# Kernel optimization log

Hardware: AMD Instinct MI355X
Metric: run time of the kernel (lower is better)

## Reference

```python
"""Hybrid parallel-branch backbone for a flow-matching generator over latent tokens.

Runs DEPTH layers of one trunk. Each layer is a single adaLN-modulated mixer sub-layer.
Three softmax token mixers run in parallel on the same normalised input:
  A: grouped-query attention with per-head QK RMS-norm and 2-D axial rotary positions,
  B: multi-head latent attention (low-rank compressed KV, decoupled 2-D rotary key),
  C: differential attention (difference of two softmax maps, learned lambda, per-head subln).
Each branch output is multiplied by its own SiLU gate path, projected to D_MODEL,
merged by per-channel sigmoid gates, and passed through one output projection.
Context tokens are an un-noised prefix that shares all layer weights, is modulated by
c_ctx, and reads only context keys; latent queries read all context keys plus all
latent keys in one softmax.

Inputs:  x (BATCH, SEQ, D_MODEL), c (BATCH, D_MODEL), ctx (BATCH, CTX_LEN, D_MODEL),
         c_ctx (D_MODEL,), per-layer parameters stacked on a leading DEPTH axis.
Output:  latent stream (BATCH, SEQ, D_MODEL).
"""
import math
import jax
import jax.numpy as jnp
from jax import lax
import numpy as np

D_MODEL = 2048
BATCH = 4
SEQ = 4096
DEPTH = 4

GRID_W = 64
CTX_LEN = 256
Q_BLOCK = 128
ROPE_THETA = 10000.0
EPS = 1e-6

HEAD_DIM = 128
BRANCH_WIDTH = 1024
N_BRANCHES = 3
GQA_HEADS = 8
GQA_KV_HEADS = 2
GQA_GROUP = GQA_HEADS // GQA_KV_HEADS
MLA_HEADS = 8
MLA_NOPE = 128
MLA_ROPE = 64
MLA_V = 128
MLA_KV_RANK = 512
DIFF_HEADS = 8
DIFF_QK = 64
DIFF_V = 128

IN_SIZES = (
    GQA_HEADS * HEAD_DIM,
    GQA_KV_HEADS * HEAD_DIM,
    GQA_KV_HEADS * HEAD_DIM,
    MLA_HEADS * (MLA_NOPE + MLA_ROPE),
    MLA_KV_RANK,
    MLA_ROPE,
    DIFF_HEADS * 2 * DIFF_QK,
    DIFF_HEADS * 2 * DIFF_QK,
    DIFF_HEADS * DIFF_V,
    N_BRANCHES * BRANCH_WIDTH,
    N_BRANCHES * D_MODEL,
)
IN_COLS = sum(IN_SIZES)


def rms_norm(x, w):
    x32 = x.astype(jnp.float32)
    y = x32 * lax.rsqrt(jnp.mean(jnp.square(x32), axis=-1, keepdims=True) + EPS)
    return (y * w.astype(jnp.float32)).astype(x.dtype)


def axial_rope_tables(pos_row, pos_col, rot_dim):
    axis_dim = rot_dim // 2
    inv_freq = ROPE_THETA ** (-jnp.arange(0, axis_dim, 2, dtype=jnp.float32) / axis_dim)
    ang_r = pos_row[:, None] * inv_freq
    ang_c = pos_col[:, None] * inv_freq
    ang = jnp.concatenate([ang_r, ang_r, ang_c, ang_c], axis=-1)
    return jnp.cos(ang), jnp.sin(ang)


def rotate_half(x):
    x1, x2 = jnp.split(x, 2, axis=-1)
    return jnp.concatenate([-x2, x1], axis=-1)


def apply_axial_rope(x, tab):
    cos, sin = tab
    shape = (cos.shape[0],) + (1,) * (x.ndim - 3) + (cos.shape[1],)
    cos = cos.reshape(shape).astype(x.dtype)
    sin = sin.reshape(shape).astype(x.dtype)
    xr, xc = jnp.split(x, 2, axis=-1)
    rot = jnp.concatenate([rotate_half(xr), rotate_half(xc)], axis=-1)
    return x * cos + rot * sin


def attn_probs(q, k):
    s = jnp.einsum('bqhgd,bkhd->bhgqk', q.astype(jnp.float32), k.astype(jnp.float32))
    return jax.nn.softmax(s * (q.shape[-1] ** -0.5), axis=-1)


def attn_apply(p, v):
    return jnp.einsum('bhgqk,bkhd->bqhgd', p.astype(v.dtype), v)


def sweep_query_blocks(fn, qs):
    b, n = qs[0].shape[:2]
    nblk = n // Q_BLOCK
    to_blocks = lambda a: jnp.moveaxis(a.reshape((b, nblk, Q_BLOCK) + a.shape[2:]), 1, 0)
    from_blocks = lambda a: jnp.moveaxis(a, 0, 1).reshape((b, n) + a.shape[3:])
    out = lax.map(fn, tuple(to_blocks(q) for q in qs))
    return jax.tree_util.tree_map(from_blocks, out)


def stream_qkv(h, p, tabs):
    b, n, _ = h.shape
    splits = [int(i) for i in np.cumsum(IN_SIZES)[:-1]]
    (gq, gk, gv, mq, mckv, mkr, dq, dk, dv, gate_in, merge_in) = jnp.split(h @ p['w_in'], splits, axis=-1)
    gq = rms_norm(gq.reshape(b, n, GQA_KV_HEADS, GQA_GROUP, HEAD_DIM), p['gqa_q_norm'])
    gk = rms_norm(gk.reshape(b, n, GQA_KV_HEADS, HEAD_DIM), p['gqa_k_norm'])
    gv = gv.reshape(b, n, GQA_KV_HEADS, HEAD_DIM)
    mq = mq.reshape(b, n, MLA_HEADS, 1, MLA_NOPE + MLA_ROPE)
    mq_nope = rms_norm(mq[..., :MLA_NOPE], p['mla_q_nope_norm'])
    mq_rope = rms_norm(mq[..., MLA_NOPE:], p['mla_q_rope_norm'])
    c_kv = rms_norm(mckv, p['mla_kv_norm'])
    mk_nope = rms_norm((c_kv @ p['mla_w_uk']).reshape(b, n, MLA_HEADS, MLA_NOPE), p['mla_k_nope_norm'])
    mv = (c_kv @ p['mla_w_uv']).reshape(b, n, MLA_HEADS, MLA_V)
    mk_rope = rms_norm(mkr, p['mla_k_rope_norm'])[:, :, None, :]
    dq = rms_norm(dq.reshape(b, n, DIFF_HEADS, 2, DIFF_QK), p['diff_q_norm'])
    dk = rms_norm(dk.reshape(b, n, DIFF_HEADS, 2, DIFF_QK), p['diff_k_norm'])
    dv = dv.reshape(b, n, DIFF_HEADS, DIFF_V)
    if tabs is not None:
        gq = apply_axial_rope(gq, tabs[HEAD_DIM])
        gk = apply_axial_rope(gk, tabs[HEAD_DIM])
        mq_rope = apply_axial_rope(mq_rope, tabs[MLA_ROPE])
        mk_rope = apply_axial_rope(mk_rope, tabs[MLA_ROPE])
        dq = apply_axial_rope(dq, tabs[DIFF_QK])
        dk = apply_axial_rope(dk, tabs[DIFF_QK])
    mq = jnp.concatenate([mq_nope, mq_rope], axis=-1)
    mk = jnp.concatenate([mk_nope, jnp.broadcast_to(mk_rope, (b, n, MLA_HEADS, MLA_ROPE))], axis=-1)
    queries = (gq, mq, dq[:, :, :, 0:1, :], dq[:, :, :, 1:2, :])
    kv = (gk, gv, mk, mv, dk[:, :, :, 0, :], dk[:, :, :, 1, :], dv)
    return queries, kv, gate_in, merge_in


def attend_all(queries, kv, lam):
    gq, mq, dq1, dq2 = queries
    gk, gv, mk, mv, dk1, dk2, dv = kv
    o_a = attn_apply(attn_probs(gq, gk), gv)
    o_b = attn_apply(attn_probs(mq, mk), mv)
    o_c = attn_apply(attn_probs(dq1, dk1) - lam * attn_probs(dq2, dk2), dv)
    return o_a, o_b, o_c


def merge_branches(outs, gate_in, merge_in, p, lam_init):
    o_a, o_b, o_c = outs
    b, n = gate_in.shape[:2]
    o_c = rms_norm(o_c.reshape(b, n, DIFF_HEADS, DIFF_V), p['diff_subln']) * (1.0 - lam_init)
    branches = (o_a.reshape(b, n, BRANCH_WIDTH), o_b.reshape(b, n, BRANCH_WIDTH), o_c.reshape(b, n, BRANCH_WIDTH))
    g = jnp.split(jax.nn.silu(gate_in), N_BRANCHES, axis=-1)
    m = jnp.split(jax.nn.sigmoid(merge_in + p['b_merge']), N_BRANCHES, axis=-1)
    y = (m[0] * ((branches[0] * g[0]) @ p['w_br_gqa'])
         + m[1] * ((branches[1] * g[1]) @ p['w_br_mla'])
         + m[2] * ((branches[2] * g[2]) @ p['w_br_diff']))
    return y @ p['w_out']


def setup_inputs(seed: int = 0) -> dict:
    key = jax.random.key(seed)
    ks = jax.random.split(key, 32)
    counter = iter(range(32))

    def nrm(shape, scale):
        return jax.random.normal(ks[next(counter)], shape, jnp.float32) * scale

    def gain(dim):
        return 1.0 + nrm((DEPTH, dim), 0.02)

    L = DEPTH
    return {
        'x': nrm((BATCH, SEQ, D_MODEL), 1.0),
        'c': nrm((BATCH, D_MODEL), 1.0),
        'ctx': nrm((BATCH, CTX_LEN, D_MODEL), 1.0),
        'c_ctx': nrm((D_MODEL,), 1.0),
        'norm_w': gain(D_MODEL),
        'w_ada': nrm((L, D_MODEL, 3 * D_MODEL), 0.5 * D_MODEL ** -0.5),
        'b_ada': nrm((L, 3 * D_MODEL), 0.01),
        'w_in': nrm((L, D_MODEL, IN_COLS), D_MODEL ** -0.5),
        'b_merge': nrm((L, N_BRANCHES * D_MODEL), 0.01),
        'gqa_q_norm': gain(HEAD_DIM),
        'gqa_k_norm': gain(HEAD_DIM),
        'mla_q_nope_norm': gain(MLA_NOPE),
        'mla_q_rope_norm': gain(MLA_ROPE),
        'mla_kv_norm': gain(MLA_KV_RANK),
        'mla_w_uk': nrm((L, MLA_KV_RANK, MLA_HEADS * MLA_NOPE), MLA_KV_RANK ** -0.5),
        'mla_w_uv': nrm((L, MLA_KV_RANK, MLA_HEADS * MLA_V), MLA_KV_RANK ** -0.5),
        'mla_k_nope_norm': gain(MLA_NOPE),
        'mla_k_rope_norm': gain(MLA_ROPE),
        'diff_q_norm': gain(DIFF_QK),
        'diff_k_norm': gain(DIFF_QK),
        'diff_lambda_q1': nrm((L, DIFF_QK), 0.1),
        'diff_lambda_k1': nrm((L, DIFF_QK), 0.1),
        'diff_lambda_q2': nrm((L, DIFF_QK), 0.1),
        'diff_lambda_k2': nrm((L, DIFF_QK), 0.1),
        'diff_subln': gain(DIFF_V),
        'w_br_gqa': nrm((L, BRANCH_WIDTH, D_MODEL), BRANCH_WIDTH ** -0.5),
        'w_br_mla': nrm((L, BRANCH_WIDTH, D_MODEL), BRANCH_WIDTH ** -0.5),
        'w_br_diff': nrm((L, BRANCH_WIDTH, D_MODEL), BRANCH_WIDTH ** -0.5),
        'w_out': nrm((L, D_MODEL, D_MODEL), D_MODEL ** -0.5),
    }


def reference(x, c, ctx, c_ctx, norm_w, w_ada, b_ada, w_in, b_merge,
              gqa_q_norm, gqa_k_norm,
              mla_q_nope_norm, mla_q_rope_norm, mla_kv_norm, mla_w_uk, mla_w_uv,
              mla_k_nope_norm, mla_k_rope_norm,
              diff_q_norm, diff_k_norm, diff_lambda_q1, diff_lambda_k1,
              diff_lambda_q2, diff_lambda_k2, diff_subln,
              w_br_gqa, w_br_mla, w_br_diff, w_out):
    n = x.shape[1]
    rows = n // GRID_W
    pos_row = jnp.repeat(jnp.arange(rows, dtype=jnp.float32), GRID_W)
    pos_col = jnp.tile(jnp.arange(GRID_W, dtype=jnp.float32), rows)
    tabs = {d: axial_rope_tables(pos_row, pos_col, d) for d in (HEAD_DIM, MLA_ROPE, DIFF_QK)}

    silu_c = jax.nn.silu(c)
    silu_cc = jax.nn.silu(c_ctx)
    for l in range(DEPTH):
        p = dict(
            w_in=w_in[l], b_merge=b_merge[l],
            gqa_q_norm=gqa_q_norm[l], gqa_k_norm=gqa_k_norm[l],
            mla_q_nope_norm=mla_q_nope_norm[l], mla_q_rope_norm=mla_q_rope_norm[l],
            mla_kv_norm=mla_kv_norm[l], mla_w_uk=mla_w_uk[l], mla_w_uv=mla_w_uv[l],
            mla_k_nope_norm=mla_k_nope_norm[l], mla_k_rope_norm=mla_k_rope_norm[l],
            diff_q_norm=diff_q_norm[l], diff_k_norm=diff_k_norm[l], diff_subln=diff_subln[l],
            w_br_gqa=w_br_gqa[l], w_br_mla=w_br_mla[l], w_br_diff=w_br_diff[l], w_out=w_out[l],
        )
        shift, scale, gate = jnp.split(silu_c @ w_ada[l] + b_ada[l], 3, axis=-1)
        shift_c, scale_c, gate_c = jnp.split(silu_cc @ w_ada[l] + b_ada[l], 3, axis=-1)
        h_lat = rms_norm(x, norm_w[l]) * (1.0 + scale[:, None, :]) + shift[:, None, :]
        h_ctx = rms_norm(ctx, norm_w[l]) * (1.0 + scale_c) + shift_c

        q_lat, kv_lat, gate_lat, merge_lat = stream_qkv(h_lat, p, tabs)
        q_ctx, kv_ctx, gate_ctx, merge_ctx = stream_qkv(h_ctx, p, None)

        lam_init = 0.8 - 0.6 * math.exp(-0.3 * l)
        lam = (jnp.exp(jnp.sum(diff_lambda_q1[l].astype(jnp.float32) * diff_lambda_k1[l].astype(jnp.float32)))
               - jnp.exp(jnp.sum(diff_lambda_q2[l].astype(jnp.float32) * diff_lambda_k2[l].astype(jnp.float32)))
               + lam_init)

        kv_all = tuple(jnp.concatenate([kc, kl], axis=1) for kc, kl in zip(kv_ctx, kv_lat))
        o_lat = sweep_query_blocks(lambda qb: attend_all(qb, kv_all, lam), q_lat)
        out_lat = merge_branches(o_lat, gate_lat, merge_lat, p, lam_init)
        if l < DEPTH - 1:
            o_ctx = attend_all(q_ctx, kv_ctx, lam)
            out_ctx = merge_branches(o_ctx, gate_ctx, merge_ctx, p, lam_init)
            ctx = ctx + gate_c * out_ctx
        x = x + gate[:, None, :] * out_lat
    return x
```

## Files before the change

kernel.hip:

```cpp
#include <hip/hip_runtime.h>
#include <hip/hip_cooperative_groups.h>
#include <cstdio>
#include <cstdint>
namespace cg = cooperative_groups;

#ifndef MK_MASK
#define MK_MASK 127
#endif
#ifndef MK_ATYPE
#define MK_ATYPE 7
#endif
#ifndef MK_G1T
#define MK_G1T 127
#endif
#ifndef ATT_SD_A
#define ATT_SD_A 2
#endif
#ifndef ATT_SD_B
#define ATT_SD_B 1
#endif
#ifndef ATT_SD_C
#define ATT_SD_C 2
#endif
#ifndef ATT_DBL_B
// ... 173 lines not shown
#pragma unroll
        for (int a = 0; a < 2; ++a)
#pragma unroll
            for (int b = 0; b < 2; ++b)
#pragma unroll
                for (int m = 0; m < 4; ++m)
#pragma unroll
                    for (int n = 0; n < 2; ++n) acc[a][b][m][n] = (f32x4){0.f, 0.f, 0.f, 0.f};
        cur = nxt; cA = nA; cB = nB; ++ui;
        if (wr == 1) PG8_BAR;
    }
    PG8_WAIT_V(0);
    PG8_BAR;
#undef PG8_SA
#undef PG8_SB
#undef PG8_STAGE
#undef PG8_LDA
#undef PG8_LDB
#undef PG8_MMA
#undef PG8_WAIT_V
#undef PG8_WAIT_L
#undef PG8_BAR
#undef PG8_SCHED
}
}
using pg8::Unit;

__device__ __forceinline__ int in_src_col(int n) {
    const int tile = n >> 8, s = n & 255, bj = s >> 7, wc = (s >> 5) & 3, c = s & 31;
    const int d128 = 64 * (wc & 1) + 32 * bj + c, g128 = wc >> 1;
    const int d64 = 32 * (c >> 4) + 16 * bj + (c & 15), g64 = wc;
    if (tile < 4) return (tile * 2 + g128) * 128 + d128;
    if (tile == 4) return 1024 + g128 * 128 + d128;
    if (tile == 5) return 1280 + s;
    if (tile < 10) return 1536 + ((tile - 6) * 2 + g128) * 192 + d128;
    if (tile < 12) return 1536 + ((tile - 10) * 4 + g64) * 192 + 128 + d64;
    if (tile < 14) return 3072 + (tile - 12) * 256 + s;
    if (tile == 14) return g64 == 0 ? 3584 + d64 : -1;
    if (tile < 19) return 3648 + ((tile - 15) * 4 + g64) * 64 + d64;
    if (tile < 23) return 4672 + ((tile - 19) * 4 + g64) * 64 + d64;
    if (tile < 27) return 5696 + (tile - 23) * 256 + s;
    if (tile < 39) return 6720 + (tile - 27) * 256 + s;
    return 9792 + (tile - 39) * 256 + s;
}
__device__ __forceinline__ int up_src_col(int n) {
    if (n >= 1024) return n;
    const int tile = n >> 8, s = n & 255, bj = s >> 7, wc = (s >> 5) & 3, c = s & 31;
    return (tile * 2 + (wc >> 1)) * 128 + 64 * (wc & 1) + 32 * bj + c;
}

template <int GS>
__device__ __forceinline__ void norm_rope_store(const f32x4 (&acc)[2][2][4][2], int pm, int wr, int wc, int fr, int fq, int wid,
                                                const float* __restrict__ w, const float* __restrict__ tcos, const float* __restrict__ tsin, bool rope,
                                                const float (&pre)[2][4], bf16_t* __restrict__ dst, int ld, int gbase, int ncopies, int copystride, LAS float* xch) {
    const int dbase = (GS == 128) ? 64 * (wc & 1) + 8 * fq : 32 * (fq >> 1) + 8 * (fq & 1);
    const int bjs = (GS == 128) ? 32 : 16;
    const int axis = (GS == 128) ? (wc & 1) : (fq >> 1);
    const int i0 = (GS == 128) ? 8 * fq : 8 * (fq & 1);
    constexpr int NF = (GS == 128) ? 32 : 16;
    const int wavebase = gbase + ((GS == 128) ? 64 * (wc & 1) : 0) + 8 * fq;
    float ssq[2][4];
#pragma unroll
    for (int ai = 0; ai < 2; ++ai)
#pragma unroll
        for (int m = 0; m < 4; ++m) {
            float s = 0.f;
#pragma unroll
            for (int bj = 0; bj < 2; ++bj)
#pragma unroll
                for (int n = 0; n < 2; ++n)
#pragma unroll
                    for (int j = 0; j < 4; ++j) { const float v = acc[ai][bj][m][n][j] * pre[ai][m]; s += v * v; }
            s += __shfl_xor(s, 16); s += __shfl_xor(s, 32);
            ssq[ai][m] = s;
        }
    if constexpr (GS == 128) {
        if (fq == 0) {
#pragma unroll
            for (int ai = 0; ai < 2; ++ai)
#pragma unroll
                for (int m = 0; m < 4; ++m) xch[wid * 128 + ai * 64 + m * 16 + fr] = ssq[ai][m];
        }
        asm volatile("s_waitcnt lgkmcnt(0)" ::: "memory"); __builtin_amdgcn_s_barrier();
#pragma unroll
        for (int ai = 0; ai < 2; ++ai)
#pragma unroll
            for (int m = 0; m < 4; ++m) ssq[ai][m] += xch[(wid ^ 1) * 128 + ai * 64 + m * 16 + fr];
    }
#pragma unroll
    for (int ai = 0; ai < 2; ++ai)
#pragma unroll
        for (int m = 0; m < 4; ++m) {
            const int rl = ai * 128 + wr * 64 + m * 16 + fr;
            const size_t row = (size_t)pm * 256 + rl;
            const float rinv = rsqrtf(ssq[ai][m] * (1.f / GS) + EPS) * pre[ai][m];
            const int t = (pm & 15) * 256 + rl; const int pos = axis ? (t & 63) : (t >> 6);
            u32x4 k0, k1;
#pragma unroll
            for (int n = 0; n < 2; ++n) {
                const f32x4 w0 = *(const f32x4*)(w + dbase + 4 * n), w1 = *(const f32x4*)(w + dbase + bjs + 4 * n);
                f32x4 y0 = acc[ai][0][m][n] * rinv * w0, y1 = acc[ai][1][m][n] * rinv * w1;
                if (rope) {
                    const f32x4 c = *(const f32x4*)(tcos + pos * NF + i0 + 4 * n), sn = *(const f32x4*)(tsin + pos * NF + i0 + 4 * n);
                    const f32x4 o0 = y0 * c - y1 * sn, o1 = y1 * c + y0 * sn;
                    y0 = o0; y1 = o1;
                }
                if (n == 0) { k0.x = cvt_pk_bf16(y0[0], y0[1]); k0.y = cvt_pk_bf16(y0[2], y0[3]); k1.x = cvt_pk_bf16(y1[0], y1[1]); k1.y = cvt_pk_bf16(y1[2], y1[3]); }
                else { k0.z = cvt_pk_bf16(y0[0], y0[1]); k0.w = cvt_pk_bf16(y0[2], y0[3]); k1.z = cvt_pk_bf16(y1[0], y1[1]); k1.w = cvt_pk_bf16(y1[2], y1[3]); }
            }
            bf16_t* p = dst + row * ld + wavebase;
            for (int cp = 0; cp < ncopies; ++cp) { *(u32x4*)(p + cp * copystride) = k0; *(u32x4*)(p + cp * copystride + 32) = k1; }
            __builtin_amdgcn_sched_barrier(0);
        }
}

struct EpiIn {
    static constexpr bool MID = false;
    bf16_t *QA, *KA, *VA, *QB, *KB, *CKV, *QC, *KC, *VC, *GATE, *MRG; float* SS;
    const float *wAq, *wAk, *wBqn, *wBqr, *wBkr, *wCq, *wCk, *bmerge;
    const float *tc64, *ts64, *tc128, *ts128;
    LAS float* xch;
    template <int ACT>
    __device__ __forceinline__ void plain(const f32x4 (&acc)[2][2][4][2], int pm, int wr, int wc, int fr, int fq, bf16_t* dst, int ld, int col0) const {
        const int colw = col0 + 32 * wc + 8 * fq;
        f32x4 b[2][2];
#pragma unroll
        for (int bj = 0; bj < 2; ++bj)
#pragma unroll
            for (int n = 0; n < 2; ++n) b[bj][n] = (ACT == 2) ? *(const f32x4*)(bmerge + colw + bj * 128 + 4 * n) : (f32x4){0.f, 0.f, 0.f, 0.f};
#pragma unroll
        for (int ai = 0; ai < 2; ++ai)
#pragma unroll
            for (int m = 0; m < 4; ++m) {
                const size_t row = (size_t)pm * 256 + ai * 128 + wr * 64 + m * 16 + fr;
#pragma unroll
                for (int bj = 0; bj < 2; ++bj) {
                    f32x4 v0 = acc[ai][bj][m][0], v1 = acc[ai][bj][m][1];
                    if (ACT == 1) { for (int j = 0; j < 4; ++j) { v0[j] = silu_f(v0[j]); v1[j] = silu_f(v1[j]); } }
                    if (ACT == 2) { v0 = v0 + b[bj][0]; v1 = v1 + b[bj][1]; for (int j = 0; j < 4; ++j) { v0[j] = sigm_f(v0[j]); v1[j] = sigm_f(v1[j]); } }
                    if (ACT == 0) store8(dst + row * ld + colw + bj * 128, v0, v1); else store8_safe(dst + row * ld + colw + bj * 128, v0, v1);
                }
                __builtin_amdgcn_sched_barrier(0);
            }
    }
    __device__ __forceinline__ void operator()(const f32x4 (&acc)[2][2][4][2], const Unit& u, int wr, int wc, int fr, int fq, int wid) const {
        const int t = u.pn, pm = u.pm; const bool rope = pm < 64;
        const float one[2][4] = {{1.f, 1.f, 1.f, 1.f}, {1.f, 1.f, 1.f, 1.f}};
        if (t < 4 && (MK_G1T & 1)) norm_rope_store<128>(acc, pm, wr, wc, fr, fq, wid, wAq, tc128, ts128, rope, one, QA, 1024, (t * 2 + (wc >> 1)) * 128, 1, 0, xch);
        else if (t == 4 && (MK_G1T & 1)) norm_rope_store<128>(acc, pm, wr, wc, fr, fq, wid, wAk, tc128, ts128, rope, one, KA, 256, (wc >> 1) * 128, 1, 0, xch);
        else if (t == 5 && (MK_G1T & 2)) plain<0>(acc, pm, wr, wc, fr, fq, VA, 256, 0);
        else if (t < 10 && (MK_G1T & 1)) norm_rope_store<128>(acc, pm, wr, wc, fr, fq, wid, wBqn, tc128, ts128, false, one, QB, 1536, ((t - 6) * 2 + (wc >> 1)) * 192, 1, 0, xch);
        else if (t < 12 && (MK_G1T & 4)) norm_rope_store<64>(acc, pm, wr, wc, fr, fq, wid, wBqr, tc64, ts64, rope, one, QB, 1536, ((t - 10) * 4 + wc) * 192 + 128, 1, 0, xch);
        else if (t < 14 && (MK_G1T & 8)) {
            plain<0>(acc, pm, wr, wc, fr, fq, CKV, 512, (t - 12) * 256);
#pragma unroll
            for (int ai = 0; ai < 2; ++ai)
#pragma unroll
                for (int m = 0; m < 4; ++m) {
                    float s = 0.f;
#pragma unroll
                    for (int bj = 0; bj < 2; ++bj)
#pragma unroll
                        for (int n = 0; n < 2; ++n)
#pragma unroll
                            for (int j = 0; j < 4; ++j) { const float v = acc[ai][bj][m][n][j]; s += v * v; }
                    s += __shfl_xor(s, 16); s += __shfl_xor(s, 32);
                    if (fq == 0) SS[((size_t)pm * 256 + ai * 128 + wr * 64 + m * 16 + fr) * 8 + (t - 12) * 4 + wc] = s;
                }
        }
        else if (t == 14 && (MK_G1T & 16)) { if (wc == 0) norm_rope_store<64>(acc, pm, wr, wc, fr, fq, wid, wBkr, tc64, ts64, rope, one, KB, 1536, 128, 8, 192, xch); }
        else if (t < 19 && (MK_G1T & 4)) norm_rope_store<64>(acc, pm, wr, wc, fr, fq, wid, wCq, tc64, ts64, rope, one, QC, 1024, ((t - 15) * 4 + wc) * 64, 1, 0, xch);
        else if (t < 23 && (MK_G1T & 4)) norm_rope_store<64>(acc, pm, wr, wc, fr, fq, wid, wCk, tc64, ts64, rope, one, KC, 1024, ((t - 19) * 4 + wc) * 64, 1, 0, xch);
        else if (t < 27 && (MK_G1T & 2)) plain<0>(acc, pm, wr, wc, fr, fq, VC, 1024, (t - 23) * 256);
        else if (t < 39 && (MK_G1T & 32)) plain<1>(acc, pm, wr, wc, fr, fq, GATE, 3072, (t - 27) * 256);
        else if (MK_G1T & 64) plain<2>(acc, pm, wr, wc, fr, fq, MRG, 6144, (t - 39) * 256);
    }
};

struct EpiUp {
    static constexpr bool MID = false;
    bf16_t *KB, *VB; const float* SS; const float* wBkn; LAS float* xch;
    __device__ __forceinline__ void operator()(const f32x4 (&acc)[2][2][4][2], const Unit& u, int wr, int wc, int fr, int fq, int wid) const {
        const int t = u.pn, pm = u.pm;
        float pre[2][4];
#pragma unroll
        for (int ai = 0; ai < 2; ++ai)
#pragma unroll
            for (int m = 0; m < 4; ++m) {
                const size_t row = (size_t)pm * 256 + ai * 128 + wr * 64 + m * 16 + fr;
                const f32x4 a = *(const f32x4*)(SS + row * 8), b = *(const f32x4*)(SS + row * 8 + 4);
                pre[ai][m] = rsqrtf(((a[0] + a[1]) + (a[2] + a[3]) + (b[0] + b[1]) + (b[2] + b[3])) * (1.f / 512.f) + EPS);
                __builtin_amdgcn_sched_barrier(0);
            }
        if (t < 4) norm_rope_store<128>(acc, pm, wr, wc, fr, fq, wid, wBkn, nullptr, nullptr, false, pre, KB, 1536, (t * 2 + (wc >> 1)) * 192, 1, 0, xch);
        else {
            const int colw = (t - 4) * 256 + 32 * wc + 8 * fq;
#pragma unroll
            for (int ai = 0; ai < 2; ++ai)
#pragma unroll
                for (int m = 0; m < 4; ++m) {
                    const size_t row = (size_t)pm * 256 + ai * 128 + wr * 64 + m * 16 + fr;
#pragma unroll
                    for (int bj = 0; bj < 2; ++bj) store8(VB + row * 1024 + colw + bj * 128, acc[ai][bj][m][0] * pre[ai][m], acc[ai][bj][m][1] * pre[ai][m]);
                    __builtin_amdgcn_sched_barrier(0);
                }
        }
    }
};

struct EpiBr {
    static constexpr bool MID = true;
    const bf16_t* MRG; bf16_t* Y;
    __device__ __forceinline__ void mid(f32x4 (&acc)[2][2][4][2], const Unit& u, int i, int wr, int wc, int fr, int fq) const {
#pragma unroll
        for (int ai = 0; ai < 2; ++ai)
#pragma unroll
            for (int m = 0; m < 4; ++m) {
                const size_t row = (size_t)u.pm * 256 + ai * 128 + wr * 64 + m * 16 + fr;
#pragma unroll
                for (int bj = 0; bj < 2; ++bj) {
                    const int col = u.pn * 256 + bj * 128 + 32 * wc + 8 * fq;
                    const u32x4 a = *(const u32x4*)(MRG + row * 6144 + (i - 1) * 2048 + col), b = *(const u32x4*)(MRG + row * 6144 + i * 2048 + col);
#pragma unroll
                    for (int q = 0; q < 4; ++q) {
// ... 3 lines not shown
                }
                __builtin_amdgcn_sched_barrier(0);
            }
    }
    __device__ __forceinline__ void operator()(const f32x4 (&acc)[2][2][4][2], const Unit& u, int wr, int wc, int fr, int fq, int wid) const {
#pragma unroll
        for (int ai = 0; ai < 2; ++ai)
#pragma unroll
            for (int m = 0; m < 4; ++m) {
                const size_t row = (size_t)u.pm * 256 + ai * 128 + wr * 64 + m * 16 + fr;
#pragma unroll
                for (int bj = 0; bj < 2; ++bj) {
                    const int col = u.pn * 256 + bj * 128 + 32 * wc + 8 * fq;
                    const u32x4 a = *(const u32x4*)(MRG + row * 6144 + 4096 + col);
                    f32x4 v0 = acc[ai][bj][m][0], v1 = acc[ai][bj][m][1];
                    v0[0] *= bf2f(a[0] & 0xffffu); v0[1] *= bf2f(a[0] >> 16); v0[2] *= bf2f(a[1] & 0xffffu); v0[3] *= bf2f(a[1] >> 16);
                    v1[0] *= bf2f(a[2] & 0xffffu); v1[1] *= bf2f(a[2] >> 16); v1[2] *= bf2f(a[3] & 0xffffu); v1[3] *= bf2f(a[3] >> 16);
                    store8(Y + row * 2048 + col, v0, v1);
                }
                __builtin_amdgcn_sched_barrier(0);
            }
    }
};

struct EpiOut {
    static constexpr bool MID = false;
    const float *xsrc, *csrc; float *xdst, *cdst; const float* mod;
    __device__ __forceinline__ void operator()(const f32x4 (&acc)[2][2][4][2], const Unit& u, int wr, int wc, int fr, int fq, int wid) const {
        const int pm = u.pm; const bool lat = pm < 64;
        const int mi = lat ? (pm >> 4) : 4;
        const float* src = lat ? xsrc : csrc - (size_t)MLAT * DM; float* dst = lat ? xdst : cdst - (size_t)MLAT * DM;
        const float* g = mod + mi * 6144 + 4096;
#pragma unroll
        for (int bj = 0; bj < 2; ++bj) {
            const int col = u.pn * 256 + bj * 128 + 32 * wc + 8 * fq;
            const f32x4 g0 = *(const f32x4*)(g + col), g1 = *(const f32x4*)(g + col + 4);
#pragma unroll
            for (int ai = 0; ai < 2; ++ai)
#pragma unroll
                for (int m = 0; m < 4; ++m) {
                    const size_t row = (size_t)pm * 256 + ai * 128 + wr * 64 + m * 16 + fr;
                    const f32x4 x0 = *(const f32x4*)(src + row * DM + col), x1 = *(const f32x4*)(src + row * DM + col + 4);
                    *(f32x4*)(dst + row * DM + col) = x0 + g0 * acc[ai][bj][m][0];
                    *(f32x4*)(dst + row * DM + col + 4) = x1 + g1 * acc[ai][bj][m][1];
                    __builtin_amdgcn_sched_barrier(0);
                }
        }
    }
};

namespace att {
#define SBAR() __builtin_amdgcn_sched_barrier(0)
__device__ __forceinline__ int crow(int r, int hi) { return (r & 3) + 8 * (r >> 2) + 4 * hi; }
template <int RB> __device__ __forceinline__ int kswz(int row, int colB) { const int x = (RB == 256) ? (row & 7) : ((row >> 1) & 7); return row * RB + (colB ^ (x << 4)); }
__device__ __forceinline__ int v_st(int k, int c) { const int kk = (k & ~0xC) | ((k & 4) << 1) | ((k & 8) >> 1); return ((kk >> 3) * 4 + (c >> 5)) * 512 + ((kk & 7) * 32 + (c & 31)) * 2; }
__device__ __forceinline__ int v_rd_base(int lane) { return ((lane & 3) << 3) | (((lane >> 2) & 3) << 6) | (((lane >> 4) & 1) << 5) | (((lane >> 5) & 1) << 8); }
constexpr int v_rd_off(int d0, int ks, int half) { return d0 * 512 + ks * 4096 + half * 2048; }
template <int OFF> __device__ __forceinline__ s16x4 tr_read(unsigned vb) {
    s16x4 r; asm volatile("ds_read_b64_tr_b16 %0, %1 offset:%2" : "=&v"(r) : "v"(vb), "i"(OFF) : "memory"); return r;
}
template <int D0> __device__ __forceinline__ void pv_one(f32x16& od, unsigned vb, bf16x8 pa0, bf16x8 pa1, bf16x8 pa2, bf16x8 pa3) {
    const s16x4 l0 = tr_read<v_rd_off(D0, 0, 0)>(vb), h0 = tr_read<v_rd_off(D0, 0, 1)>(vb), l1 = tr_read<v_rd_off(D0, 1, 0)>(vb), h1 = tr_read<v_rd_off(D0, 1, 1)>(vb);
    const s16x4 l2 = tr_read<v_rd_off(D0, 2, 0)>(vb), h2 = tr_read<v_rd_off(D0, 2, 1)>(vb), l3 = tr_read<v_rd_off(D0, 3, 0)>(vb), h3 = tr_read<v_rd_off(D0, 3, 1)>(vb);
    asm volatile("s_waitcnt lgkmcnt(0)" ::: "memory"); SBAR();
#define PK(L, H) (bf16x8){L[0], L[1], L[2], L[3], H[0], H[1], H[2], H[3]}
    od = __builtin_amdgcn_mfma_f32_32x32x16_bf16(pa0, PK(l0, h0), od, 0, 0, 0);
    od = __builtin_amdgcn_mfma_f32_32x32x16_bf16(pa1, PK(l1, h1), od, 0, 0, 0);
    od = __builtin_amdgcn_mfma_f32_32x32x16_bf16(pa2, PK(l2, h2), od, 0, 0, 0);
    od = __builtin_amdgcn_mfma_f32_32x32x16_bf16(pa3, PK(l3, h3), od, 0, 0, 0);
#undef PK
}
__device__ __forceinline__ void pv_d0(f32x16 (&o)[4], unsigned vb, bf16x8 pa0, bf16x8 pa1, bf16x8 pa2, bf16x8 pa3) {
    pv_one<0>(o[0], vb, pa0, pa1, pa2, pa3); pv_one<1>(o[1], vb, pa0, pa1, pa2, pa3); pv_one<2>(o[2], vb, pa0, pa1, pa2, pa3); pv_one<3>(o[3], vb, pa0, pa1, pa2, pa3);
}
__device__ __forceinline__ void partialSM(f32x16& p0, f32x16& p1, float C, float nMB) {
#pragma unroll
    for (int r = 0; r < 16; ++r) p0[r] = fmaf(p0[r], C, nMB);
#pragma unroll
    for (int r = 0; r < 16; ++r) p1[r] = fmaf(p1[r], C, nMB);
#pragma unroll
    for (int r = 0; r < 16; ++r) p0[r] = __builtin_amdgcn_exp2f(p0[r]);
}
__device__ __forceinline__ void finishSM(f32x16& p0, f32x16& p1, float& l_reg, bf16x8& pa0, bf16x8& pa1, bf16x8& pa2, bf16x8& pa3) {
#pragma unroll
    for (int r = 0; r < 16; ++r) p1[r] = __builtin_amdgcn_exp2f(p1[r]);
    float ps = 0;
#pragma unroll
    for (int r = 0; r < 16; ++r) ps += p0[r];
#pragma unroll
    for (int r = 0; r < 16; ++r) ps += p1[r];
    { auto rr = __builtin_amdgcn_permlane32_swap(__float_as_uint(ps), __float_as_uint(ps), false, false);
      ps = __uint_as_float(rr[0]) + __uint_as_float(rr[1]); }
    l_reg += ps;
#define PK4(P, BASE, OUT) do { unsigned a0 = cvt_pk_bf16(P[BASE + 0], P[BASE + 1]), a1 = cvt_pk_bf16(P[BASE + 2], P[BASE + 3]);   \
    unsigned b0 = cvt_pk_bf16(P[BASE + 4], P[BASE + 5]), b1 = cvt_pk_bf16(P[BASE + 6], P[BASE + 7]);                              \
    auto r0 = __builtin_amdgcn_permlane32_swap(a0, b0, false, false); auto r1 = __builtin_amdgcn_permlane32_swap(a1, b1, false, false); \
    u32x4 w = {r0[0], r1[0], r0[1], r1[1]}; OUT = *reinterpret_cast<bf16x8*>(&w); } while (0)
    PK4(p0, 0, pa0); PK4(p0, 8, pa1); PK4(p1, 0, pa2); PK4(p1, 8, pa3);
#undef PK4
}
template <int DQK>
__device__ __forceinline__ void qkt(f32x16& p0, f32x16& p1, const LAS char* Ks, const bf16x8 (&qr)[DQK / 16], int r32, int hi) {
    constexpr int RB = DQK * 2;
    p0 = f32x16{}; p1 = f32x16{};
#pragma unroll
    for (int d0 = 0; d0 < DQK / 16; ++d0) { const int cb = (d0 * 16 + hi * 8) * 2;
        const bf16x8 b0 = *(const LAS bf16x8*)(Ks + kswz<RB>(r32, cb));
        const bf16x8 b1 = *(const LAS bf16x8*)(Ks + kswz<RB>(32 + r32, cb));
        p0 = __builtin_amdgcn_mfma_f32_32x32x16_bf16(b0, qr[d0], p0, 0, 0, 0);
        p1 = __builtin_amdgcn_mfma_f32_32x32x16_bf16(b1, qr[d0], p1, 0, 0, 0);
        if (QKT_GRP > 0 && (d0 % QKT_GRP) == QKT_GRP - 1 && d0 + 1 < DQK / 16) SBAR(); }
}
constexpr int V_BYTES = 64 * 128 * 2, K_OFF = 3 * V_BYTES, K_STRIDE = 64 * 192 * 2, LI_OFF = K_OFF + 3 * K_STRIDE;

template <int DQK, bool DOUBLE>
__device__ __forceinline__ void attn_pass(const bf16_t* __restrict__ Q, int ldq, const bf16_t* __restrict__ Kg, int ldk, const bf16_t* __restrict__ Vg, int ldv,
                                          int rowc, int rowl, int NT, float C, float nMB, f32x16 (&o)[4], float& l_reg, LAS char* lds, int tid) {
    constexpr int RB = DQK * 2, NCH = DQK / 8, NLD = NCH / 8;
    const int wid = __builtin_amdgcn_readfirstlane(tid >> 6), lane = tid & 63, r32 = lane & 31, hi = lane >> 5;
    LAS char* V_lds = lds; LAS char* K_lds = lds + K_OFF;
    bf16x8 qr[DQK / 16];
    { const bf16_t* Qw = Q + (size_t)(wid * 32 + r32) * ldq + hi * 8;
#pragma unroll
      for (int d0 = 0; d0 < DQK / 16; ++d0) qr[d0] = *(const bf16x8*)(Qw + d0 * 16); }
#pragma unroll
    for (int d = 0; d < 4; ++d) o[d] = f32x16{};
    l_reg = 0.f;
    int vrow[2], vcol[2], krow[NLD], kcol[NLD];
#pragma unroll
    for (int i = 0; i < 2; ++i) { const int q = tid + 512 * i, sub = q >> 5, within = q & 31, kk = (sub >> 2) * 8 + (within >> 2);
        vrow[i] = (kk & ~0xC) | ((kk & 4) << 1) | ((kk & 8) >> 1); vcol[i] = (sub & 3) * 32 + (within & 3) * 8; }
#pragma unroll
    for (int i = 0; i < NLD; ++i) { const int q = tid + 512 * i, row = q / NCH, chp = q % NCH; const int x = (RB == 256) ? (row & 7) : ((row >> 1) & 7);
        krow[i] = row; kcol[i] = (chp ^ x) * 8; }
    const unsigned vb0 = (unsigned)(uintptr_t)V_lds + v_rd_base(lane);
#define KROW0(j) ((j) < 4 ? rowc + 64 * (j) : rowl + 64 * ((j) - 4))
#define DMA(j, b) do { const size_t _r0 = (size_t)KROW0(j); \
    _Pragma("unroll") for (int _i = 0; _i < 2; ++_i) __builtin_amdgcn_global_load_lds((const unsigned*)(Vg + (_r0 + vrow[_i]) * ldv + vcol[_i]), (LAS unsigned*)(V_lds + (b) * V_BYTES + wid * 1024 + _i * 8192), 16, 0, 0); \
    _Pragma("unroll") for (int _i = 0; _i < NLD; ++_i) __builtin_amdgcn_global_load_lds((const unsigned*)(Kg + (_r0 + krow[_i]) * ldk + kcol[_i]), (LAS unsigned*)(K_lds + (b) * K_STRIDE + wid * 1024 + _i * 8192), 16, 0, 0); } while (0)
#define VMW0() asm volatile("s_waitcnt vmcnt(0)" ::: "memory")
    bf16x8 pa0, pa1, pa2, pa3;
    __syncthreads();
    DMA(0, 0); DMA(1, 1); VMW0(); __syncthreads();
    if constexpr (!DOUBLE) {
        f32x16 p0, p1;
        DMA(2, 2);
        int bc = 0, bn = 1, bf = 2;
        for (int j = 0; j < NT; ++j) {
            SBAR(); qkt<DQK>(p0, p1, K_lds + bc * K_STRIDE, qr, r32, hi);
            partialSM(p0, p1, C, nMB); finishSM(p0, p1, l_reg, pa0, pa1, pa2, pa3); SBAR();
            pv_d0(o, vb0 + bc * V_BYTES, pa0, pa1, pa2, pa3);
            if (j + 1 < NT) { VMW0(); __syncthreads(); if (j + 3 < NT) DMA(j + 3, bc); }
            { const int _t = bc; bc = bn; bn = bf; bf = _t; }
        }
    } else {
    f32x16 pA0, pA1, pB0, pB1;
    qkt<DQK>(pA0, pA1, K_lds, qr, r32, hi); partialSM(pA0, pA1, C, nMB);
    DMA(2, 2);
    int bp = 0, bc = 1, bn = 2;
#define STEP(j, PC0, PC1, PP0, PP1) do { \
        SBAR(); qkt<DQK>(PC0, PC1, K_lds + bc * K_STRIDE, qr, r32, hi); \
        finishSM(PP0, PP1, l_reg, pa0, pa1, pa2, pa3); SBAR(); \
        pv_d0(o, vb0 + bp * V_BYTES, pa0, pa1, pa2, pa3); partialSM(PC0, PC1, C, nMB); \
        if ((j) + 1 < NT) { VMW0(); __syncthreads(); if ((j) + 2 < NT) DMA((j) + 2, bp); } \
        { const int _t = bp; bp = bc; bc = bn; bn = _t; } } while (0)
    for (int j = 1; j < NT; j += 2) {
        STEP(j, pB0, pB1, pA0, pA1);
        if (j + 1 < NT) STEP(j + 1, pA0, pA1, pB0, pB1);
    }
    finishSM(pB0, pB1, l_reg, pa0, pa1, pa2, pa3); SBAR();
    pv_d0(o, vb0 + bp * V_BYTES, pa0, pa1, pa2, pa3);
    }
#undef KROW0
#undef DMA
#undef VMW0
#undef STEP
}
__device__ __forceinline__ void row_recip(float l_reg, float (&rli)[16], LAS float* li, int r32, int hi) {
    if (hi == 0) li[r32] = l_reg;
    asm volatile("s_waitcnt lgkmcnt(0)" ::: "memory");
#pragma unroll
    for (int r = 0; r < 16; ++r) rli[r] = __builtin_amdgcn_rcpf(li[crow(r, hi)]);
    asm volatile("s_waitcnt lgkmcnt(0)" ::: "memory");
}
}

struct AttnBufs { const bf16_t *QA, *KA, *VA, *QB, *KB, *VB, *QC, *KC, *VC, *GATE; bf16_t* BR; float* SCR; const float* lamv; const float* subln; float lam_init; };

template <bool SUBLN>
__device__ __forceinline__ void attn_out(const AttnBufs& T, f32x16 (&o)[4], int type, int h, size_t orow0, LAS char* lds, int wid, int lane, int r32, int hi) {
    __syncthreads();
    LAS float* stg = (LAS float*)(lds + wid * 16896);
#pragma unroll
    for (int d0 = 0; d0 < 4; ++d0)
#pragma unroll
        for (int r = 0; r < 16; ++r) stg[att::crow(r, hi) * 132 + d0 * 32 + r32] = o[d0][r];
    asm volatile("s_waitcnt lgkmcnt(0)" ::: "memory");
    const int rr = lane >> 5, c4 = (lane & 31) * 4;
    const int col = type * 1024 + h * 128 + c4;
    f32x4 wsub = {1.f, 1.f, 1.f, 1.f};
    if (SUBLN) { wsub = *(const f32x4*)(T.subln + c4) * (1.f - T.lam_init); }
    const bf16_t* gp = T.GATE + (orow0 + rr) * 3072 + col; bf16_t* op = T.BR + (orow0 + rr) * 3072 + col;
#pragma unroll 4
    for (int i = 0; i < 16; ++i) {
        f32x4 v = *(const LAS f32x4*)(stg + (2 * i + rr) * 132 + c4);
        const u32x2 gg = *(const u32x2*)(gp + (size_t)i * 2 * 3072);
        if (SUBLN) {
            float s = (v[0] * v[0] + v[1] * v[1]) + (v[2] * v[2] + v[3] * v[3]);
            s += __shfl_xor(s, 1); s += __shfl_xor(s, 2); s += __shfl_xor(s, 4); s += __shfl_xor(s, 8); s += __shfl_xor(s, 16);
            v = v * (rsqrtf(s * (1.f / 128.f) + EPS)) * wsub;
        }
        u32x2 w; w.x = cvt_pk_bf16(v[0] * bf2f(gg.x & 0xffffu), v[1] * bf2f(gg.x >> 16)); w.y = cvt_pk_bf16(v[2] * bf2f(gg.y & 0xffffu), v[3] * bf2f(gg.y >> 16));
        *(u32x2*)(op + (size_t)i * 2 * 3072) = w;
    }
}

__device__ __forceinline__ void attn_item(const AttnBufs& T, int type, int b, int h, int qrow0, int NT, LAS char* lds, int tid_) {
    asm volatile("" : "+v"(tid_));
    const int tid = tid_, wid = __builtin_amdgcn_readfirstlane(tid >> 6), lane = tid & 63, r32 = lane & 31, hi = lane >> 5;
    const int rowc = MLAT + b * CTXL, rowl = b * SEQ;
    LAS float* li = (LAS float*)(lds + att::LI_OFF) + wid * 64;
    constexpr float LOG2E = 1.4426950408889634f;
    const size_t orow0 = (size_t)qrow0 + wid * 32;
    if (type == 0 && (MK_ATYPE & 1)) {
        f32x16 o[4]; float l_reg; float rli[16];
        att::attn_pass<128, ATT_DBL>(T.QA + (size_t)qrow0 * 1024 + h * 128, 1024, T.KA + (h >> 2) * 128, 256, T.VA + (h >> 2) * 128, 256, rowc, rowl, NT,
                            0.08838834764831845f * LOG2E, T.lamv[1], o, l_reg, lds, tid);
        att::row_recip(l_reg, rli, li, r32, hi);
#pragma unroll
        for (int d0 = 0; d0 < 4; ++d0)
#pragma unroll
            for (int r = 0; r < 16; ++r) o[d0][r] *= rli[r];
        attn_out<false>(T, o, 0, h, orow0, lds, wid, lane, r32, hi);
    } else if (type == 1 && (MK_ATYPE & 2)) {
        f32x16 o[4]; float l_reg; float rli[16];
        att::attn_pass<192, false>(T.QB + (size_t)qrow0 * 1536 + h * 192, 1536, T.KB + h * 192, 1536, T.VB + h * 128, 1024, rowc, rowl, NT,
                            0.07216878364870323f * LOG2E, T.lamv[2], o, l_reg, lds, tid);
        att::row_recip(l_reg, rli, li, r32, hi);
#pragma unroll
        for (int d0 = 0; d0 < 4; ++d0)
#pragma unroll
            for (int r = 0; r < 16; ++r) o[d0][r] *= rli[r];
        attn_out<false>(T, o, 1, h, orow0, lds, wid, lane, r32, hi);
    } else if (MK_ATYPE & 4) {
        f32x16 o[4]; float l_reg; float rli[16];
        att::attn_pass<64, ATT_DBL>(T.QC + (size_t)qrow0 * 1024 + h * 128, 1024, T.KC + h * 128, 1024, T.VC + h * 128, 1024, rowc, rowl, NT,
                           0.125f * LOG2E, T.lamv[3], o, l_reg, lds, tid);
        att::row_recip(l_reg, rli, li, r32, hi);
        f32x4* scr = (f32x4*)(T.SCR + ((size_t)blockIdx.x * 512 + tid) * 64);
#pragma unroll
        for (int d0 = 0; d0 < 4; ++d0)
#pragma unroll
            for (int q = 0; q < 4; ++q) scr[d0 * 4 + q] = (f32x4){o[d0][q * 4] * rli[q * 4], o[d0][q * 4 + 1] * rli[q * 4 + 1], o[d0][q * 4 + 2] * rli[q * 4 + 2], o[d0][q * 4 + 3] * rli[q * 4 + 3]};
        att::attn_pass<64, ATT_DBL>(T.QC + (size_t)qrow0 * 1024 + h * 128 + 64, 1024, T.KC + h * 128 + 64, 1024, T.VC + h * 128, 1024, rowc, rowl, NT,
                           0.125f * LOG2E, T.lamv[3], o, l_reg, lds, tid);
        att::row_recip(l_reg, rli, li, r32, hi);
        const float lam = T.lamv[0];
#pragma unroll
        for (int d0 = 0; d0 < 4; ++d0)
#pragma unroll
            for (int q = 0; q < 4; ++q) { const f32x4 a = scr[d0 * 4 + q];
#pragma unroll
                for (int j = 0; j < 4; ++j) o[d0][q * 4 + j] = a[j] - lam * (o[d0][q * 4 + j] * rli[q * 4 + j]); }
        attn_out<true>(T, o, 2, h, orow0, lds, wid, lane, r32, hi);
    }
}

__device__ __forceinline__ void transpose_item(const float* __restrict__ W, int ldw, int k0, int srccol4, const float* __restrict__ kscale,
                                               bf16_t* __restrict__ WT, int ldt, int n0, int kdst0, LAS float* scr, int lane) {
    const int ks = lane >> 4, n4 = (lane & 15) * 4;
#pragma unroll 8
    for (int i = 0; i < 16; ++i) { const int kk = 4 * i + ks;
        f32x4 v = srccol4 >= 0 ? *(const f32x4*)(W + (size_t)(k0 + kk) * ldw + srccol4) : (f32x4){0.f, 0.f, 0.f, 0.f};
        if (kscale) v = v * kscale[k0 + kk];
        LAS float* d = scr + kk * 65 + n4; d[0] = v[0]; d[1] = v[1]; d[2] = v[2]; d[3] = v[3]; }
    asm volatile("s_waitcnt lgkmcnt(0)" ::: "memory");
    const int nn = lane & 7, c = lane >> 3;
#pragma unroll
    for (int j = 0; j < 8; ++j) { const int n = nn + 8 * j; const LAS float* s = scr + (8 * c) * 65 + n;
        u32x4 o; o.x = cvt_pk_bf16(s[0 * 65], s[1 * 65]); o.y = cvt_pk_bf16(s[2 * 65], s[3 * 65]); o.z = cvt_pk_bf16(s[4 * 65], s[5 * 65]); o.w = cvt_pk_bf16(s[6 * 65], s[7 * 65]);
        *(u32x4*)(WT + (size_t)(n0 + n) * ldt + kdst0 + k0 + 8 * c) = o; }
    asm volatile("s_waitcnt lgkmcnt(0)" ::: "memory");
}
__device__ const float INVF32[16] = {1.000000000e+00f, 5.623413324e-01f, 3.162277639e-01f, 1.778279394e-01f, 1.000000015e-01f, 5.623413250e-02f, 3.162277490e-02f, 1.778279431e-02f,
    9.999999776e-03f, 5.623413250e-03f, 3.162277630e-03f, 1.778279431e-03f, 1.000000047e-03f, 5.623413017e-04f, 3.162277571e-04f, 1.778279402e-04f};
__device__ const float INVF64[32] = {1.000000000e+00f, 7.498942614e-01f, 5.623413324e-01f, 4.216965139e-01f, 3.162277639e-01f, 2.371373773e-01f, 1.778279394e-01f, 1.333521307e-01f,
    1.000000015e-01f, 7.498941571e-02f, 5.623413250e-02f, 4.216965288e-02f, 3.162277490e-02f, 2.371373773e-02f, 1.778279431e-02f, 1.333521493e-02f, 9.999999776e-03f, 7.498941850e-03f,
    5.623413250e-03f, 4.216964822e-03f, 3.162277630e-03f, 2.371373586e-03f, 1.778279431e-03f, 1.333521446e-03f, 1.000000047e-03f, 7.498942432e-04f, 5.623413017e-04f, 4.216965172e-04f,
    3.162277571e-04f, 2.371373703e-04f, 1.778279402e-04f, 1.333521504e-04f};
__device__ __forceinline__ void sincos_d(double x, float& s, float& c) {
    const double twopi = 6.283185307179586476925;
    const double k = __builtin_rint(x / twopi), r = x - k * twopi, r2 = r * r;
    double st = r, ct = 1.0, ss = r, cs = 1.0;
    for (int n = 1; n <= 16; ++n) { ct *= -r2 / (double)((2 * n - 1) * (2 * n)); st *= -r2 / (double)((2 * n) * (2 * n + 1)); cs += ct; ss += st; }
    s = (float)ss; c = (float)cs;
}
__device__ __forceinline__ float absmax_n(const float* w, int n) { float m = 0.f; for (int i = 0; i < n; ++i) m = fmaxf(m, fabsf(w[i])); return m; }

typedef unsigned v4u_unused_t;
#define XB_TMO      128
#define XB_XCNT(j)  (256  + 64 * (j))
#define XB_XSUB(j)  (1280 + 64 * (j))
#define XB_XGEN(j)  (2304 + 64 * (j))
#define XB_TOP      3328
#define XB_TOPGEN   3392
#define XCD_BAR_WORDS 3456
#define XB_SPIN_CAP (1u << 18)

// ... 338 lines not shown
```

Baseline: 11.61 ms.

## Fold softmax scale into Q projection epilogue and seed QK accumulators with offset

```diff
diff --git a/kernel.hip b/kernel.hip
--- a/kernel.hip
+++ b/kernel.hip
@@ -249,7 +249,7 @@
 template <int GS>
 __device__ __forceinline__ void norm_rope_store(const f32x4 (&acc)[2][2][4][2], int pm, int wr, int wc, int fr, int fq, int wid,
                                                 const float* __restrict__ w, const float* __restrict__ tcos, const float* __restrict__ tsin, bool rope,
-                                                const float (&pre)[2][4], bf16_t* __restrict__ dst, int ld, int gbase, int ncopies, int copystride, LAS float* xch) {
+                                                const float (&pre)[2][4], bf16_t* __restrict__ dst, int ld, int gbase, int ncopies, int copystride, LAS float* xch, const float qs = 1.f) {
     const int dbase = (GS == 128) ? 64 * (wc & 1) + 8 * fq : 32 * (fq >> 1) + 8 * (fq & 1);
     const int bjs = (GS == 128) ? 32 : 16;
     const int axis = (GS == 128) ? (wc & 1) : (fq >> 1);
@@ -290,7 +290,7 @@
         for (int m = 0; m < 4; ++m) {
             const int rl = ai * 128 + wr * 64 + m * 16 + fr;
             const size_t row = (size_t)pm * 256 + rl;
-            const float rinv = rsqrtf(ssq[ai][m] * (1.f / GS) + EPS) * pre[ai][m];
+            const float rinv = rsqrtf(ssq[ai][m] * (1.f / GS) + EPS) * pre[ai][m] * qs;
             const int t = (pm & 15) * 256 + rl; const int pos = axis ? (t & 63) : (t >> 6);
             u32x4 k0, k1;
 #pragma unroll
@@ -343,11 +343,11 @@
     __device__ __forceinline__ void operator()(const f32x4 (&acc)[2][2][4][2], const Unit& u, int wr, int wc, int fr, int fq, int wid) const {
         const int t = u.pn, pm = u.pm; const bool rope = pm < 64;
         const float one[2][4] = {{1.f, 1.f, 1.f, 1.f}, {1.f, 1.f, 1.f, 1.f}};
-        if (t < 4 && (MK_G1T & 1)) norm_rope_store<128>(acc, pm, wr, wc, fr, fq, wid, wAq, tc128, ts128, rope, one, QA, 1024, (t * 2 + (wc >> 1)) * 128, 1, 0, xch);
+        if (t < 4 && (MK_G1T & 1)) norm_rope_store<128>(acc, pm, wr, wc, fr, fq, wid, wAq, tc128, ts128, rope, one, QA, 1024, (t * 2 + (wc >> 1)) * 128, 1, 0, xch, 0.08838834764831845f * 1.4426950408889634f);
         else if (t == 4 && (MK_G1T & 1)) norm_rope_store<128>(acc, pm, wr, wc, fr, fq, wid, wAk, tc128, ts128, rope, one, KA, 256, (wc >> 1) * 128, 1, 0, xch);
         else if (t == 5 && (MK_G1T & 2)) plain<0>(acc, pm, wr, wc, fr, fq, VA, 256, 0);
-        else if (t < 10 && (MK_G1T & 1)) norm_rope_store<128>(acc, pm, wr, wc, fr, fq, wid, wBqn, tc128, ts128, false, one, QB, 1536, ((t - 6) * 2 + (wc >> 1)) * 192, 1, 0, xch);
-        else if (t < 12 && (MK_G1T & 4)) norm_rope_store<64>(acc, pm, wr, wc, fr, fq, wid, wBqr, tc64, ts64, rope, one, QB, 1536, ((t - 10) * 4 + wc) * 192 + 128, 1, 0, xch);
+        else if (t < 10 && (MK_G1T & 1)) norm_rope_store<128>(acc, pm, wr, wc, fr, fq, wid, wBqn, tc128, ts128, false, one, QB, 1536, ((t - 6) * 2 + (wc >> 1)) * 192, 1, 0, xch, 0.07216878364870323f * 1.4426950408889634f);
+        else if (t < 12 && (MK_G1T & 4)) norm_rope_store<64>(acc, pm, wr, wc, fr, fq, wid, wBqr, tc64, ts64, rope, one, QB, 1536, ((t - 10) * 4 + wc) * 192 + 128, 1, 0, xch, 0.07216878364870323f * 1.4426950408889634f);
         else if (t < 14 && (MK_G1T & 8)) {
             plain<0>(acc, pm, wr, wc, fr, fq, CKV, 512, (t - 12) * 256);
 #pragma unroll
@@ -366,7 +366,7 @@
                 }
         }
         else if (t == 14 && (MK_G1T & 16)) { if (wc == 0) norm_rope_store<64>(acc, pm, wr, wc, fr, fq, wid, wBkr, tc64, ts64, rope, one, KB, 1536, 128, 8, 192, xch); }
-        else if (t < 19 && (MK_G1T & 4)) norm_rope_store<64>(acc, pm, wr, wc, fr, fq, wid, wCq, tc64, ts64, rope, one, QC, 1024, ((t - 15) * 4 + wc) * 64, 1, 0, xch);
+        else if (t < 19 && (MK_G1T & 4)) norm_rope_store<64>(acc, pm, wr, wc, fr, fq, wid, wCq, tc64, ts64, rope, one, QC, 1024, ((t - 15) * 4 + wc) * 64, 1, 0, xch, 0.125f * 1.4426950408889634f);
         else if (t < 23 && (MK_G1T & 4)) norm_rope_store<64>(acc, pm, wr, wc, fr, fq, wid, wCk, tc64, ts64, rope, one, KC, 1024, ((t - 19) * 4 + wc) * 64, 1, 0, xch);
         else if (t < 27 && (MK_G1T & 2)) plain<0>(acc, pm, wr, wc, fr, fq, VC, 1024, (t - 23) * 256);
         else if (t < 39 && (MK_G1T & 32)) plain<1>(acc, pm, wr, wc, fr, fq, GATE, 3072, (t - 27) * 256);
@@ -476,7 +476,7 @@
 namespace att {
 #define SBAR() __builtin_amdgcn_sched_barrier(0)
 __device__ __forceinline__ int crow(int r, int hi) { return (r & 3) + 8 * (r >> 2) + 4 * hi; }
-template <int RB> __device__ __forceinline__ int kswz(int row, int colB) { const int x = (RB == 256) ? (row & 7) : ((row >> 1) & 7); return row * RB + (colB ^ (x << 4)); }
+template <int RB> __device__ __forceinline__ int kswz(int row, int colB) { const int x = (RB == 256) ? (row & 15) : ((row >> 1) & 7); return row * RB + (colB ^ (x << 4)); }
 __device__ __forceinline__ int v_st(int k, int c) { const int kk = (k & ~0xC) | ((k & 4) << 1) | ((k & 8) >> 1); return ((kk >> 3) * 4 + (c >> 5)) * 512 + ((kk & 7) * 32 + (c & 31)) * 2; }
 __device__ __forceinline__ int v_rd_base(int lane) { return ((lane & 3) << 3) | (((lane >> 2) & 3) << 6) | (((lane >> 4) & 1) << 5) | (((lane >> 5) & 1) << 8); }
 constexpr int v_rd_off(int d0, int ks, int half) { return d0 * 512 + ks * 4096 + half * 2048; }
@@ -497,11 +497,7 @@
 __device__ __forceinline__ void pv_d0(f32x16 (&o)[4], unsigned vb, bf16x8 pa0, bf16x8 pa1, bf16x8 pa2, bf16x8 pa3) {
     pv_one<0>(o[0], vb, pa0, pa1, pa2, pa3); pv_one<1>(o[1], vb, pa0, pa1, pa2, pa3); pv_one<2>(o[2], vb, pa0, pa1, pa2, pa3); pv_one<3>(o[3], vb, pa0, pa1, pa2, pa3);
 }
-__device__ __forceinline__ void partialSM(f32x16& p0, f32x16& p1, float C, float nMB) {
-#pragma unroll
-    for (int r = 0; r < 16; ++r) p0[r] = fmaf(p0[r], C, nMB);
-#pragma unroll
-    for (int r = 0; r < 16; ++r) p1[r] = fmaf(p1[r], C, nMB);
+__device__ __forceinline__ void partialSM(f32x16& p0, f32x16& p1) {
 #pragma unroll
     for (int r = 0; r < 16; ++r) p0[r] = __builtin_amdgcn_exp2f(p0[r]);
 }
@@ -524,9 +520,10 @@
 #undef PK4
 }
 template <int DQK>
-__device__ __forceinline__ void qkt(f32x16& p0, f32x16& p1, const LAS char* Ks, const bf16x8 (&qr)[DQK / 16], int r32, int hi) {
+__device__ __forceinline__ void qkt(f32x16& p0, f32x16& p1, const LAS char* Ks, const bf16x8 (&qr)[DQK / 16], int r32, int hi, float nMB) {
     constexpr int RB = DQK * 2;
-    p0 = f32x16{}; p1 = f32x16{};
+#pragma unroll
+    for (int r = 0; r < 16; ++r) { p0[r] = nMB; p1[r] = nMB; }
 #pragma unroll
     for (int d0 = 0; d0 < DQK / 16; ++d0) { const int cb = (d0 * 16 + hi * 8) * 2;
         const bf16x8 b0 = *(const LAS bf16x8*)(Ks + kswz<RB>(r32, cb));
@@ -539,7 +536,7 @@
 
 template <int DQK, bool DOUBLE>
 __device__ __forceinline__ void attn_pass(const bf16_t* __restrict__ Q, int ldq, const bf16_t* __restrict__ Kg, int ldk, const bf16_t* __restrict__ Vg, int ldv,
-                                          int rowc, int rowl, int NT, float C, float nMB, f32x16 (&o)[4], float& l_reg, LAS char* lds, int tid) {
+                                          int rowc, int rowl, int NT, float nMB, f32x16 (&o)[4], float& l_reg, LAS char* lds, int tid) {
     constexpr int RB = DQK * 2, NCH = DQK / 8, NLD = NCH / 8;
     const int wid = __builtin_amdgcn_readfirstlane(tid >> 6), lane = tid & 63, r32 = lane & 31, hi = lane >> 5;
     LAS char* V_lds = lds; LAS char* K_lds = lds + K_OFF;
@@ -555,7 +552,7 @@
     for (int i = 0; i < 2; ++i) { const int q = tid + 512 * i, sub = q >> 5, within = q & 31, kk = (sub >> 2) * 8 + (within >> 2);
         vrow[i] = (kk & ~0xC) | ((kk & 4) << 1) | ((kk & 8) >> 1); vcol[i] = (sub & 3) * 32 + (within & 3) * 8; }
 #pragma unroll
-    for (int i = 0; i < NLD; ++i) { const int q = tid + 512 * i, row = q / NCH, chp = q % NCH; const int x = (RB == 256) ? (row & 7) : ((row >> 1) & 7);
+    for (int i = 0; i < NLD; ++i) { const int q = tid + 512 * i, row = q / NCH, chp = q % NCH; const int x = (RB == 256) ? (row & 15) : ((row >> 1) & 7);
         krow[i] = row; kcol[i] = (chp ^ x) * 8; }
     const unsigned vb0 = (unsigned)(uintptr_t)V_lds + v_rd_base(lane);
 #define KROW0(j) ((j) < 4 ? rowc + 64 * (j) : rowl + 64 * ((j) - 4))
@@ -571,21 +568,21 @@
         DMA(2, 2);
         int bc = 0, bn = 1, bf = 2;
         for (int j = 0; j < NT; ++j) {
-            SBAR(); qkt<DQK>(p0, p1, K_lds + bc * K_STRIDE, qr, r32, hi);
-            partialSM(p0, p1, C, nMB); finishSM(p0, p1, l_reg, pa0, pa1, pa2, pa3); SBAR();
+            SBAR(); qkt<DQK>(p0, p1, K_lds + bc * K_STRIDE, qr, r32, hi, nMB);
+            partialSM(p0, p1); finishSM(p0, p1, l_reg, pa0, pa1, pa2, pa3); SBAR();
             pv_d0(o, vb0 + bc * V_BYTES, pa0, pa1, pa2, pa3);
             if (j + 1 < NT) { VMW0(); __syncthreads(); if (j + 3 < NT) DMA(j + 3, bc); }
             { const int _t = bc; bc = bn; bn = bf; bf = _t; }
         }
     } else {
     f32x16 pA0, pA1, pB0, pB1;
-    qkt<DQK>(pA0, pA1, K_lds, qr, r32, hi); partialSM(pA0, pA1, C, nMB);
+    qkt<DQK>(pA0, pA1, K_lds, qr, r32, hi, nMB); partialSM(pA0, pA1);
     DMA(2, 2);
     int bp = 0, bc = 1, bn = 2;
 #define STEP(j, PC0, PC1, PP0, PP1) do { \
-        SBAR(); qkt<DQK>(PC0, PC1, K_lds + bc * K_STRIDE, qr, r32, hi); \
+        SBAR(); qkt<DQK>(PC0, PC1, K_lds + bc * K_STRIDE, qr, r32, hi, nMB); \
         finishSM(PP0, PP1, l_reg, pa0, pa1, pa2, pa3); SBAR(); \
-        pv_d0(o, vb0 + bp * V_BYTES, pa0, pa1, pa2, pa3); partialSM(PC0, PC1, C, nMB); \
+        pv_d0(o, vb0 + bp * V_BYTES, pa0, pa1, pa2, pa3); partialSM(PC0, PC1); \
         if ((j) + 1 < NT) { VMW0(); __syncthreads(); if ((j) + 2 < NT) DMA((j) + 2, bp); } \
         { const int _t = bp; bp = bc; bc = bn; bn = _t; } } while (0)
     for (int j = 1; j < NT; j += 2) {
@@ -649,7 +646,7 @@
     if (type == 0 && (MK_ATYPE & 1)) {
         f32x16 o[4]; float l_reg; float rli[16];
         att::attn_pass<128, ATT_DBL>(T.QA + (size_t)qrow0 * 1024 + h * 128, 1024, T.KA + (h >> 2) * 128, 256, T.VA + (h >> 2) * 128, 256, rowc, rowl, NT,
-                            0.08838834764831845f * LOG2E, T.lamv[1], o, l_reg, lds, tid);
+                            T.lamv[1], o, l_reg, lds, tid);
         att::row_recip(l_reg, rli, li, r32, hi);
 #pragma unroll
         for (int d0 = 0; d0 < 4; ++d0)
@@ -659,7 +656,7 @@
     } else if (type == 1 && (MK_ATYPE & 2)) {
         f32x16 o[4]; float l_reg; float rli[16];
         att::attn_pass<192, false>(T.QB + (size_t)qrow0 * 1536 + h * 192, 1536, T.KB + h * 192, 1536, T.VB + h * 128, 1024, rowc, rowl, NT,
-                            0.07216878364870323f * LOG2E, T.lamv[2], o, l_reg, lds, tid);
+                            T.lamv[2], o, l_reg, lds, tid);
         att::row_recip(l_reg, rli, li, r32, hi);
 #pragma unroll
         for (int d0 = 0; d0 < 4; ++d0)
@@ -669,7 +666,7 @@
     } else if (MK_ATYPE & 4) {
         f32x16 o[4]; float l_reg; float rli[16];
         att::attn_pass<64, ATT_DBL>(T.QC + (size_t)qrow0 * 1024 + h * 128, 1024, T.KC + h * 128, 1024, T.VC + h * 128, 1024, rowc, rowl, NT,
-                           0.125f * LOG2E, T.lamv[3], o, l_reg, lds, tid);
+                           T.lamv[3], o, l_reg, lds, tid);
         att::row_recip(l_reg, rli, li, r32, hi);
         f32x4* scr = (f32x4*)(T.SCR + ((size_t)blockIdx.x * 512 + tid) * 64);
 #pragma unroll
@@ -677,7 +674,7 @@
 #pragma unroll
             for (int q = 0; q < 4; ++q) scr[d0 * 4 + q] = (f32x4){o[d0][q * 4] * rli[q * 4], o[d0][q * 4 + 1] * rli[q * 4 + 1], o[d0][q * 4 + 2] * rli[q * 4 + 2], o[d0][q * 4 + 3] * rli[q * 4 + 3]};
         att::attn_pass<64, ATT_DBL>(T.QC + (size_t)qrow0 * 1024 + h * 128 + 64, 1024, T.KC + h * 128 + 64, 1024, T.VC + h * 128, 1024, rowc, rowl, NT,
-                           0.125f * LOG2E, T.lamv[3], o, l_reg, lds, tid);
+                           T.lamv[3], o, l_reg, lds, tid);
         att::row_recip(l_reg, rli, li, r32, hi);
         const float lam = T.lamv[0];
 #pragma unroll
```

Result: faster. 11.36 ms (-2.1%).
